# Performance work log

Hardware: AMD Instinct MI355X
Metric: run time of the kernel (lower is better)

Reference implementation:

```python
"""Hybrid diffusion / flow-matching backbone: 4 interleaved layers over latent tokens with a context prefix.

Layer i uses token mixer (i mod 2): 0 = differential attention with 2-D axial rotary positions,
1 = short gated convolution (LFM2 style). Every layer is followed by a gated ConvFFN.
All sub-layers are pre-RMSNorm and adaLN-modulated (shift, scale, gate from SiLU(cond) through a
per-layer linear map), with plain residual adds. There is one final RMSNorm.
Context tokens pass through the same layer weights, are modulated by c_ctx, and read only
context tokens. Latent queries attend in one softmax to all latent keys plus all context keys.

Inputs : x (BATCH, SEQ, D_MODEL), c (BATCH, D_MODEL), ctx (BATCH, CTX_LEN, D_MODEL), c_ctx (D_MODEL,)
         plus stacked per-layer weights (see setup_inputs).
Output : (BATCH, SEQ, D_MODEL) latent stream after the final RMSNorm.
"""
import math
import jax, jax.numpy as jnp
from jax import lax

D_MODEL = 2048
BATCH = 2
SEQ = 8192
DEPTH = 4

GRID_W = 64
CTX_LEN = 256
N_MIXERS = 2
N_ATTN = (DEPTH + N_MIXERS - 1) // N_MIXERS
N_CONV = DEPTH // N_MIXERS
DIFF_HEADS = 8
HEAD_DIM = 128
V_HEAD_DIM = 2 * HEAD_DIM
QK_WIDTH = DIFF_HEADS * 2 * HEAD_DIM
V_WIDTH = DIFF_HEADS * V_HEAD_DIM
QKV_WIDTH = 2 * QK_WIDTH + V_WIDTH
ROPE_THETA = 10000.0
Q_BLOCK = 128
CONV_W = 3
D_FF = 5632
N_MOD = 6
EPS = 1e-6


def rmsnorm(x, gain=None):
    xf = x.astype(jnp.float32)
    y = (xf * lax.rsqrt(jnp.mean(xf * xf, axis=-1, keepdims=True) + EPS)).astype(x.dtype)
    return y if gain is None else y * gain


def adaln(cond, w_ada, b_ada):
    mod = jax.nn.silu(cond) @ w_ada + b_ada
    return jnp.split(mod, N_MOD, axis=-1)


def modulate(h, shift, scale):
    return h * (1.0 + scale) + shift


def dwconv3(x, w):
    xp = jnp.pad(x, ((0, 0), (1, 1), (0, 0)))
    return xp[:, :-2] * w[0] + xp[:, 1:-1] * w[1] + xp[:, 2:] * w[2]


def axial_rope_tables(n_tokens):
    rows = n_tokens // GRID_W
    row = jnp.repeat(jnp.arange(rows, dtype=jnp.float32), GRID_W)
    col = jnp.tile(jnp.arange(GRID_W, dtype=jnp.float32), rows)
    half = HEAD_DIM // 2
    inv_freq = 1.0 / (ROPE_THETA ** (jnp.arange(0, half, 2, dtype=jnp.float32) / half))
    ang_r = row[:, None] * inv_freq
    ang_c = col[:, None] * inv_freq
    return (jnp.cos(ang_r), jnp.sin(ang_r), jnp.cos(ang_c), jnp.sin(ang_c))


def _rot_half(x, cos, sin):
    x1, x2 = jnp.split(x, 2, axis=-1)
    return jnp.concatenate([x1 * cos - x2 * sin, x2 * cos + x1 * sin], axis=-1)


def apply_axial_rope(x, tables):
    cr, sr, cc, sc = [t[None, :, None, None, :].astype(x.dtype) for t in tables]
    xr, xcol = jnp.split(x, 2, axis=-1)
    return jnp.concatenate([_rot_half(xr, cr, sr), _rot_half(xcol, cc, sc)], axis=-1)


def diff_attn_core(q, k, v, lam):
    s = jnp.einsum('bqhid,bkhid->bhiqk', q, k) * (HEAD_DIM ** -0.5)
    p = jax.nn.softmax(s.astype(jnp.float32), axis=-1)
    a = p[:, :, 0] - lam * p[:, :, 1]
    return jnp.einsum('bhqk,bkhe->bqhe', a.astype(v.dtype), v)


def latent_diff_attn(q, k_all, v_all, lam):
    b, t = q.shape[0], q.shape[1]
    nb = t // Q_BLOCK
    qb = q.reshape(b, nb, Q_BLOCK, DIFF_HEADS, 2, HEAD_DIM).transpose(1, 0, 2, 3, 4, 5)
    out = lax.map(lambda qblk: diff_attn_core(qblk, k_all, v_all, lam), qb)
    return out.transpose(1, 0, 2, 3, 4).reshape(b, t, DIFF_HEADS, V_HEAD_DIM)


def diff_head_out(o, subln_gain, lam_init, w_o):
    o = rmsnorm(o, subln_gain) * (1.0 - lam_init)
    return o.reshape(o.shape[0], o.shape[1], V_WIDTH) @ w_o


def split_qk(y, t):
    b = y.shape[0]
    return y.reshape(b, t, DIFF_HEADS, 2, HEAD_DIM)


def diff_attn_mixer(hl, hc, w_qkv, w_o, lq1, lk1, lq2, lk2, subln_gain, lam_init, rope_tables, need_ctx_out):
    b, t = hl.shape[0], hl.shape[1]
    lc = hc.shape[1]
    lam = (jnp.exp(jnp.sum(lq1.astype(jnp.float32) * lk1.astype(jnp.float32)))
           - jnp.exp(jnp.sum(lq2.astype(jnp.float32) * lk2.astype(jnp.float32))) + lam_init)
    yl = hl @ w_qkv
    ql = apply_axial_rope(split_qk(yl[..., :QK_WIDTH], t), rope_tables)
    kl = apply_axial_rope(split_qk(yl[..., QK_WIDTH:2 * QK_WIDTH], t), rope_tables)
    vl = yl[..., 2 * QK_WIDTH:].reshape(b, t, DIFF_HEADS, V_HEAD_DIM)
    if need_ctx_out:
        yc = hc @ w_qkv
        qc = split_qk(yc[..., :QK_WIDTH], lc)
        kv_c = yc[..., QK_WIDTH:]
    else:
        kv_c = hc @ w_qkv[:, QK_WIDTH:]
    kc = split_qk(kv_c[..., :QK_WIDTH], lc)
    vc = kv_c[..., QK_WIDTH:].reshape(b, lc, DIFF_HEADS, V_HEAD_DIM)
    k_all = jnp.concatenate([kl, kc], axis=1)
    v_all = jnp.concatenate([vl, vc], axis=1)
    out_l = diff_head_out(latent_diff_attn(ql, k_all, v_all, lam), subln_gain, lam_init, w_o)
    out_c = None
    if need_ctx_out:
        out_c = diff_head_out(diff_attn_core(qc, kc, vc, lam), subln_gain, lam_init, w_o)
    return out_l, out_c


def short_conv_mixer(h, w_in, conv_w, w_out):
    y = h @ w_in
    gb, gc, xv = jnp.split(y, 3, axis=-1)
    return (gb * dwconv3(gc * xv, conv_w)) @ w_out


def conv_ffn(h, w_up, conv_w, w_down):
    u = dwconv3(h @ w_up, conv_w)
    g, v = jnp.split(u, 2, axis=-1)
    return (jax.nn.silu(g) * v) @ w_down


def setup_inputs(seed: int = 0) -> dict:
    key = jax.random.key(seed)
    ks = jax.random.split(key, 24)
    f32 = jnp.float32
    nrm = lambda k, shape, s: jax.random.normal(k, shape, f32) * s
    d = D_MODEL
    return {
        "x": nrm(ks[0], (BATCH, SEQ, d), 1.0),
        "c": nrm(ks[1], (BATCH, d), 1.0),
        "ctx": nrm(ks[2], (BATCH, CTX_LEN, d), 1.0),
        "c_ctx": nrm(ks[3], (d,), 1.0),
        "w_ada": nrm(ks[4], (DEPTH, d, N_MOD * d), 0.5 * d ** -0.5),
        "b_ada": nrm(ks[5], (DEPTH, N_MOD * d), 0.02),
        "attn_w_qkv": nrm(ks[6], (N_ATTN, d, QKV_WIDTH), d ** -0.5),
        "attn_w_o": nrm(ks[7], (N_ATTN, V_WIDTH, d), V_WIDTH ** -0.5),
        "attn_lambda_q1": nrm(ks[8], (N_ATTN, HEAD_DIM), 0.1),
        "attn_lambda_k1": nrm(ks[9], (N_ATTN, HEAD_DIM), 0.1),
        "attn_lambda_q2": nrm(ks[10], (N_ATTN, HEAD_DIM), 0.1),
        "attn_lambda_k2": nrm(ks[11], (N_ATTN, HEAD_DIM), 0.1),
        "attn_subln_gain": 1.0 + nrm(ks[12], (N_ATTN, V_HEAD_DIM), 0.02),
        "sconv_w_in": nrm(ks[13], (N_CONV, d, 3 * d), d ** -0.5),
        "sconv_conv": nrm(ks[14], (N_CONV, CONV_W, d), CONV_W ** -0.5),
        "sconv_w_out": nrm(ks[15], (N_CONV, d, d), d ** -0.5),
        "ffn_w_up": nrm(ks[16], (DEPTH, d, 2 * D_FF), d ** -0.5),
        "ffn_conv": nrm(ks[17], (DEPTH, CONV_W, 2 * D_FF), CONV_W ** -0.5),
        "ffn_w_down": nrm(ks[18], (DEPTH, D_FF, d), D_FF ** -0.5),
        "final_gain": 1.0 + nrm(ks[19], (d,), 0.02),
    }


def reference(x, c, ctx, c_ctx, w_ada, b_ada, attn_w_qkv, attn_w_o, attn_lambda_q1, attn_lambda_k1,
              attn_lambda_q2, attn_lambda_k2, attn_subln_gain, sconv_w_in, sconv_conv, sconv_w_out,
              ffn_w_up, ffn_conv, ffn_w_down, final_gain):
    n_tokens = x.shape[1]
    rope_tables = axial_rope_tables(n_tokens)
    last_attn = max(i for i in range(DEPTH) if i % N_MIXERS == 0)
    xl, xc = x, ctx
    for i in range(DEPTH):
        ctx_update = i < last_attn
        ctx_read = i <= last_attn and i % N_MIXERS == 0
        sh1, sc1, g1, sh2, sc2, g2 = [m[:, None, :] for m in adaln(c, w_ada[i], b_ada[i])]
        hl = modulate(rmsnorm(xl), sh1, sc1)
        if ctx_update or ctx_read:
            csh1, csc1, cg1, csh2, csc2, cg2 = adaln(c_ctx, w_ada[i], b_ada[i])
            hc = modulate(rmsnorm(xc), csh1, csc1)
        if i % N_MIXERS == 0:
            a = i // N_MIXERS
            lam_init = 0.8 - 0.6 * math.exp(-0.3 * i)
            yl, yc = diff_attn_mixer(hl, hc, attn_w_qkv[a], attn_w_o[a], attn_lambda_q1[a], attn_lambda_k1[a],
                                     attn_lambda_q2[a], attn_lambda_k2[a], attn_subln_gain[a], lam_init,
                                     rope_tables, ctx_update)
        else:
            j = i // N_MIXERS
            yl = short_conv_mixer(hl, sconv_w_in[j], sconv_conv[j], sconv_w_out[j])
            if ctx_update:
                yc = short_conv_mixer(hc, sconv_w_in[j], sconv_conv[j], sconv_w_out[j])
        xl = xl + g1 * yl
        xl = xl + g2 * conv_ffn(modulate(rmsnorm(xl), sh2, sc2), ffn_w_up[i], ffn_conv[i], ffn_w_down[i])
        if ctx_update:
            xc = xc + cg1 * yc
            xc = xc + cg2 * conv_ffn(modulate(rmsnorm(xc), csh2, csc2), ffn_w_up[i], ffn_conv[i], ffn_w_down[i])
    return rmsnorm(xl, final_gain)
```

## Files before the change

### kernel.hip

```cpp
#include <hip/hip_runtime.h>
#include <hip/hip_bf16.h>
#include <cstdio>
#include <cstdint>

#ifndef MK_PER_PHASE
#define MK_PER_PHASE 0
#endif

constexpr int DM = 2048, NBATCH = 2, SEQ = 8192, CTXL = 256, DEPTH = 4;
constexpr int ROWS_B = SEQ + CTXL;
constexpr int R = NBATCH * ROWS_B;
constexpr int PAN_B = ROWS_B / 256;
constexpr int NPAN = R / 256;
constexpr int QKVW = 6144, DFF = 5632, UPW = 2 * DFF, NMODW = 6 * DM;
constexpr float EPS = 1e-6f;
constexpr int NWAVES = 8;

__constant__ float INV_FREQ[32] = {1.f, 0.749894202f, 0.562341332f, 0.421696514f, 0.316227764f, 0.237137392f, 0.177827939f, 0.133352146f, 0.100000001f, 0.0749894157f, 0.0562341288f,
    0.0421696492f, 0.0316227786f, 0.0237137359f, 0.0177827943f, 0.0133352149f, 0.00999999978f, 0.00749894232f, 0.00562341325f, 0.00421696482f, 0.00316227786f, 0.00237137382f, 0.00177827943f,
    0.00133352145f, 0.00100000005f, 0.000749894185f, 0.000562341302f, 0.000421696546f, 0.000316227786f, 0.000237137385f, 0.00017782794f, 0.00013335215f};

__device__ __forceinline__ int opaque_tid(int wid_s) { int t = wid_s * 64 + (int)__builtin_amdgcn_mbcnt_hi(~0u, __builtin_amdgcn_mbcnt_lo(~0u, 0u)); asm volatile("" : "+v"(t)); return t; }

template <int X> __device__ __forceinline__ float swz_xor(float v) { return __builtin_bit_cast(float, __builtin_amdgcn_ds_swizzle(__builtin_bit_cast(int, v), (X << 10) | 0x1f)); }
__device__ __forceinline__ float half_sum32(float v) { v += swz_xor<1>(v); v += swz_xor<2>(v); v += swz_xor<4>(v); v += swz_xor<8>(v); v += swz_xor<16>(v); return v; }

namespace pg8 {
#define PG8_LAS __attribute__((address_space(3)))
typedef unsigned short bf16_t;
typedef short bf16x8 __attribute__((ext_vector_type(8)));
typedef float f32x4 __attribute__((ext_vector_type(4)));
typedef float f32x2 __attribute__((ext_vector_type(2)));
typedef unsigned u32x4 __attribute__((ext_vector_type(4)));
constexpr int BM = 256, BK = 64, HALF = 128, HTB = HALF * BK * 2  , STAGE_BYTES = 8 * HTB, NXCD = 8;

__host__ __device__ __forceinline__ int lds_byte(int r, int c) { const int st = (r >> 4) * 2 + (c >> 5), rr = r & 15, cc = c & 31, ob = rr * 64 + cc * 2; return st * 1024 + (ob ^ (((ob >> 9) & 1) << 5)); }
__host__ __device__ __forceinline__ void stage_rc(int b, int& R_, int& C_) { const int st = b / 1024, sb = b % 1024, swz = sb ^ (((sb >> 9) & 1) << 5); R_ = (st >> 1) * 16 + swz / 64; C_ = (st & 1) * 32 + (swz % 64) / 2; }
__host__ __device__ __forceinline__ int perm32(int rho) { const int n = rho >> 4, i = rho & 15; return 8 * (i >> 2) + 4 * n + (i & 3); }

struct Unit { int pm, pn, k0, nt, kpart, swap, part, pnb; };
struct Gemm { const bf16_t* A; const bf16_t* Bt; int K; };

struct PanelOrder {
    int nM, nN, nwg, G, c, ktiles, cfg;
    __device__ __forceinline__ void init(int nM_, int nN_, int G_, int c_, int skip_, int ktiles_, int ksplit_ = 0, int wgm_ = 4, int vswap_ = 0) { nM = nM_; nN = nN_; nwg = nM * nN; G = G_; c = c_; ktiles = ktiles_; cfg = skip_ | (ksplit_ << 4) | (wgm_ << 8) | (vswap_ << 16); }
    __device__ __forceinline__ bool next(int i, Unit& u) const {
        const int skip = cfg & 15, ksplit = (cfg >> 4) & 15, WGM = (cfg >> 8) & 255, vswap = cfg >> 16;
        const long L = (long)i * G + c;
        if (L >= nwg) { const int sidx = (int)(L - nwg); if (sidx >= 2 * nN * ksplit) return false;
            const int ts = sidx / ksplit, kp = sidx % ksplit, per = ktiles / ksplit;
            u.pm = (ts < nN) ? 32 : 65; u.pn = (ts < nN) ? ts : ts - nN; u.k0 = kp * per; u.nt = per; u.kpart = kp; u.swap = (vswap && u.pn >= vswap) ? 1 : 0; u.part = 0; u.pnb = u.pn; return true; }
        int wgid = (int)L; { const int q = nwg / NXCD, r = nwg % NXCD, xcd = wgid % NXCD, off = wgid / NXCD; wgid = (xcd < r ? xcd * (q + 1) : r * (q + 1) + (xcd - r) * q) + off; }
        const int nig = WGM * nN, gid = wgid / nig, fm = gid * WGM, gsz = (nM - fm) < WGM ? (nM - fm) : WGM;
        int pm = fm + ((wgid % nig) % gsz); u.pn = (wgid % nig) / gsz;
        if (skip) pm += (pm >= 32) ? 1 : 0;
        u.pm = pm; u.k0 = 0; u.nt = ktiles; u.kpart = -1; u.swap = (vswap && u.pn >= vswap) ? 1 : 0; u.part = 0; u.pnb = u.pn; return true;
    }
    __device__ __forceinline__ void a_ready(const Unit&) const {}
    __device__ __forceinline__ void done(const Unit&) const {}
};

struct QkvOrder {
    int G, c;
    __device__ __forceinline__ static void map(int nN, int L, int& pm, int& pn) {
        const int nwg = 64 * nN; int wgid = L; { const int q = nwg / NXCD, xcd = wgid % NXCD, off = wgid / NXCD; wgid = xcd * q + off; }
        const int nig = 4 * nN; pm = (wgid / nig) * 4 + ((wgid % nig) & 3); pn = (wgid % nig) >> 2; pm += (pm >= 32) ? 1 : 0;
    }
    __device__ __forceinline__ bool next(int i, Unit& u) const {
        u.k0 = 0; u.nt = DM / 128; u.kpart = -1;
        const int nq = (1024 - c + G - 1) / G, nv = (512 - c + G - 1) / G;
        if (i < nq) { map(16, i * G + c, u.pm, u.pn); u.swap = 0; u.part = 0; u.pnb = u.pn; return true; }
        i -= nq;
        if (i < 2 * nv) { int pn; map(8, (i >> 1) * G + c, u.pm, pn); u.pn = 16 + pn; u.swap = 1; u.part = 1 + (i & 1); u.pnb = u.pn + ((i & 1) ? 8 : 0); return true; }
        i -= 2 * nv;
        for (int x = c; x < 48; x += G) {
            const int nu = (x < 32) ? 1 : 2;
            if (i < nu) { if (x < 32) { u.pm = (x < 16) ? 32 : 65; u.pn = x & 15; u.swap = 0; u.part = 0; u.pnb = u.pn; }
                          else { const int y = x - 32; u.pm = (y < 8) ? 32 : 65; u.pn = 16 + (y & 7); u.swap = 1; u.part = 1 + i; u.pnb = u.pn + (i ? 8 : 0); }
                          return true; }
            i -= nu; }
        return false;
    }
    __device__ __forceinline__ void a_ready(const Unit&) const {}
    __device__ __forceinline__ void done(const Unit&) const {}
};

__device__ __forceinline__ unsigned cvt_pk_bf16(float lo, float hi) { unsigned r; asm volatile("v_cvt_pk_bf16_f32 %0, %1, %2" : "=v"(r) : "v"(lo), "v"(hi)); return r; }

struct EpiStoreBf16 {
    static constexpr bool PERM = true, AFTER_DRAIN = false, SIMPLE_STORE = true;
    bf16_t* O; int ldc;
    __device__ __forceinline__ void operator()(const f32x4 (&acc)[2][2][4][2], const Unit& u, int wr, int wc, int fr, int fq) const {
        const int row0 = u.pm * BM + wr * 64 + fr; const int col0 = u.pn * BM + wc * 32 + 8 * fq;
#pragma unroll
        for (int ai = 0; ai < 2; ++ai)
#pragma unroll
            for (int m = 0; m < 4; ++m) { bf16_t* rowp = O + (size_t)(row0 + ai * HALF + m * 16) * ldc + col0;
#pragma unroll
                for (int bj = 0; bj < 2; ++bj) { const f32x4 v0 = acc[ai][bj][m][0], v1 = acc[ai][bj][m][1];
                    u32x4 w; w.x = cvt_pk_bf16(v0[0], v0[1]); w.y = cvt_pk_bf16(v0[2], v0[3]); w.z = cvt_pk_bf16(v1[0], v1[1]); w.w = cvt_pk_bf16(v1[2], v1[3]);
                    *(u32x4*)(rowp + bj * HALF) = w; } }
    }
};
__device__ __forceinline__ unsigned pk4_fp8(float a, float b, float c, float d) {
    int w = __builtin_amdgcn_cvt_pk_fp8_f32(a, b, 0, false); w = __builtin_amdgcn_cvt_pk_fp8_f32(c, d, w, true); return (unsigned)w; }
typedef unsigned u32x2 __attribute__((ext_vector_type(2)));
struct EpiQKV {
    static constexpr bool PERM = true, AFTER_DRAIN = false, SIMPLE_STORE = true;
    unsigned char* Q8; const float* rope; unsigned char* KT; unsigned char* VT; int wid0;
    __device__ __forceinline__ void operator()(const f32x4 (&acc)[2][2][4][2], const Unit& u, int wr_, int wc_, int fr_, int fq_) const {
        const int tid_ = opaque_tid(wid0), wid_ = __builtin_amdgcn_readfirstlane(tid_ >> 6), lane_ = tid_ & 63, wr = wid_ >> 2, wc = wid_ & 3, fr = lane_ & 15, fq = lane_ >> 4;
        (void)wr_; (void)wc_; (void)fr_; (void)fq_;
        const int pp = u.pm % PAN_B, bb = u.pm / PAN_B;
        if (u.swap) {
            const int hh_ = u.pn - 16;
#pragma unroll
            for (int ai = 0; ai < 2; ++ai)
#pragma unroll
                for (int m = 0; m < 4; ++m) { const int vc = ai * HALF + wr * 64 + m * 16 + fr, cb = vc >> 5, nn = vc & 31;
#pragma unroll
                    for (int bj = 0; bj < 2; ++bj) { const int jt = pp * 4 + 2 * bj + (wc >> 1), f = wc & 1;
                        unsigned char* img = VT + ((size_t)((bb * 8 + hh_) * 132 + jt) * 16384 + (size_t)(cb * 2048 + f * 1024 + 4 * fq));
                        const f32x4 v0 = acc[ai][bj][m][0], v1 = acc[ai][bj][m][1];
                        constexpr float IW = 1.f / 64.f;
                        *(unsigned*)(img + nn * 16) = pk4_fp8(v0[0] * IW, v0[1] * IW, v0[2] * IW, v0[3] * IW);
                        *(unsigned*)(img + (nn + 32) * 16) = pk4_fp8(v1[0] * IW, v1[1] * IW, v1[2] * IW, v1[3] * IW); } }
            return; }
        const bool do_rope = (pp != 32);
        const int t0 = pp * 256 + wr * 64 + fr; const int f0 = 16 * (wc & 1) + 4 * fq;
        const int cl = wc * 32 + 8 * fq;
#pragma unroll
        for (int ai = 0; ai < 2; ++ai)
#pragma unroll
            for (int m = 0; m < 4; ++m) { const int rowu = u.pm * BM + ai * HALF + wr * 64 + m * 16 + fr;
                const int jt = pp * 4 + 2 * ai + wr, kr = 16 * m + fr;
                f32x4 cs0 = (f32x4){1.f, 0.f, 1.f, 0.f}, cs1 = cs0;
                if (do_rope) { const int t = t0 + ai * HALF + m * 16; const int pos = (wc < 2) ? (t >> 6) : (t & 63);
                    const f32x4* cp = (const f32x4*)(rope + (size_t)(pos * 32 + f0) * 2); cs0 = cp[0]; cs1 = cp[1]; }
#pragma unroll
                for (int bj = 0; bj < 2; ++bj) { const f32x4 v0 = acc[ai][bj][m][0], v1 = acc[ai][bj][m][1];
                    const float a0 = v0[0] * cs0[0] - v0[1] * cs0[1], a1 = v0[1] * cs0[0] + v0[0] * cs0[1];
                    const float a2 = v0[2] * cs0[2] - v0[3] * cs0[3], a3 = v0[3] * cs0[2] + v0[2] * cs0[3];
                    const float b0 = v1[0] * cs1[0] - v1[1] * cs1[1], b1 = v1[1] * cs1[0] + v1[0] * cs1[1];
                    const float b2 = v1[2] * cs1[2] - v1[3] * cs1[3], b3 = v1[3] * cs1[2] + v1[2] * cs1[3];
                    constexpr float SQC = 0.3570958286295132f / 64.f;
                    u32x2 w; w.x = pk4_fp8(a0 * SQC, a1 * SQC, a2 * SQC, a3 * SQC); w.y = pk4_fp8(b0 * SQC, b1 * SQC, b2 * SQC, b3 * SQC);
                    unsigned char* dst;
                    if (u.pn < 8) dst = Q8 + (size_t)rowu * DM + u.pn * BM + bj * HALF + cl;
                    else { const int hs = (u.pn - 8) * 2 + bj;
                        dst = KT + ((size_t)((bb * 16 + hs) * 132 + jt) * 8192 + (size_t)((((kr >> 5) * 2 + (cl >> 6)) * 2 + ((cl >> 4) & 1)) * 1024 + ((kr & 31) + 32 * ((cl >> 5) & 1)) * 16 + (cl & 15))); }
                    *(u32x2*)dst = w; } }
    }
};
struct EpiResidual {
    static constexpr bool PERM = false, AFTER_DRAIN = false, SIMPLE_STORE = false;
    float* X; const float* gate3; int gstride; const float* xin; const float* cin; float* slab; const float* zeros;
    __device__ __forceinline__ void operator()(const f32x4 (&acc)[2][2][4][2], const Unit& u, int wr, int wc, int fr, int fq) const {
        const int pp = u.pm % PAN_B, bb = u.pm / PAN_B; const int set = (pp == 32) ? 2 : bb;
        const float* g = gate3 + (size_t)set * gstride;
        const int col0 = u.pn * BM + wc * 32 + 4 * fq;
        f32x4 gv[2][2];
#pragma unroll
        for (int bj = 0; bj < 2; ++bj)
#pragma unroll
            for (int n = 0; n < 2; ++n) gv[bj][n] = *(const f32x4*)(g + col0 + bj * HALF + n * 16);
        const bool part = u.kpart >= 0;
        float* dstb = part ? slab + ((size_t)u.kpart * 512 + (size_t)bb * 256) * DM : X + (size_t)u.pm * BM * DM;
        const float* srcb = part ? zeros : (xin ? ((pp == 32) ? cin + (size_t)bb * CTXL * DM : xin + (size_t)(bb * SEQ + pp * 256) * DM) : X + (size_t)u.pm * BM * DM);
        const size_t sstr = part ? 0 : DM;
#pragma unroll
        for (int ai = 0; ai < 2; ++ai)
#pragma unroll
            for (int m = 0; m < 4; ++m) { const int rr = ai * HALF + wr * 64 + m * 16 + fr; float* rowp = dstb + (size_t)rr * DM + col0; const float* rowb = srcb + (size_t)rr * sstr + col0;
#pragma unroll
                for (int bj = 0; bj < 2; ++bj)
// ... 224 lines not shown
            PG8_WAIT_L(8); PG8_BAR; PG8_WAIT_L(0); PG8_MMA(0, 0, At, B0); PG8_BAR; PG8_SCHED;
            PG8_LDB(B1, 0, 1); PG8_STAGE(PG8_SB(0, 0), b2, voffB);
            PG8_BAR; PG8_WAIT_L(0); PG8_MMA(0, 1, At, B1); PG8_BAR;
            PG8_LDA(At, 0, 1); PG8_STAGE(PG8_SA(0, 0), a2, voffA);
            PG8_BAR; PG8_WAIT_L(0); PG8_MMA(1, 0, At, B0); PG8_BAR; PG8_SCHED;
            PG8_STAGE(PG8_SB(0, 1), b2 + hstep, voffB);
            PG8_WAIT_V(6); PG8_BAR; PG8_MMA(1, 1, At, B1); PG8_BAR;
            PG8_LDB(B0, 1, 0); PG8_SCHED; PG8_LDA(At, 1, 0); PG8_STAGE(PG8_SA(0, 1), a2 + hstep, voffA);
            PG8_WAIT_L(8); PG8_BAR; PG8_WAIT_L(0); PG8_MMA(0, 0, At, B0); PG8_BAR; PG8_SCHED;
            PG8_LDB(B1, 1, 1); PG8_STAGE(PG8_SB(1, 0), b3, voffB);
            PG8_BAR; PG8_WAIT_L(0); PG8_MMA(0, 1, At, B1); PG8_BAR;
            PG8_LDA(At, 1, 1); PG8_STAGE(PG8_SA(1, 0), a3, voffA);
            PG8_BAR; PG8_WAIT_L(0); PG8_MMA(1, 0, At, B0); PG8_BAR; PG8_SCHED;
            PG8_STAGE(PG8_SB(1, 1), b3 + hstep, voffB);
            PG8_WAIT_V(6); PG8_BAR; PG8_MMA(1, 1, At, B1); PG8_BAR;
            }
        }
        if constexpr (ALIGN_EPI) { if (wr == 0) PG8_BAR; }
        if constexpr (!Epi::AFTER_DRAIN) { if (cur.part != 1) E(acc, cur, wr, wc, fr, fq);
            S.done(cur); }
        if (!has_next) break;
        if (nxt.part != 2)
#pragma unroll
        for (int a = 0; a < 2; ++a)
#pragma unroll
            for (int b = 0; b < 2; ++b)
#pragma unroll
                for (int m = 0; m < 4; ++m)
#pragma unroll
                    for (int n = 0; n < 2; ++n) acc[a][b][m][n] = (f32x4){0.f, 0.f, 0.f, 0.f};
        cur = nxt; cA = nA; cB = nB; ++ui; nt = cur.nt;
        if constexpr (ALIGN_EPI) { if (wr == 1) PG8_BAR; }
    }
    PG8_WAIT_V(0);
    if constexpr (!ALIGN_EPI) { if (wr == 0) PG8_BAR; }
    PG8_BAR;
#undef PG8_SA
#undef PG8_SB
#undef PG8_STAGE
#undef PG8_LDA
#undef PG8_LDB
#undef PG8_MMA
#undef PG8_WAIT_V
#undef PG8_WAIT_L
#undef PG8_BAR
#undef PG8_SCHED
}
}

namespace att {
using bf16 = __hip_bfloat16;
constexpr int D = 128, NW = 8, QBLK = 32, KVBLK = 64;
constexpr float SCALE = 0.088388347648318440f;
constexpr float THR = 8.f;
constexpr int LDQ = QKVW, LDK = QKVW, LDO = 2048;
constexpr size_t SHM_V = KVBLK * D * 2, SHM_K = KVBLK * D * 2, SHM_ATTN = 2 * SHM_V + 2 * SHM_K + NW * 64 * 4;
using bf16x8 = __attribute__((ext_vector_type(8))) short;
using s16x4  = __attribute__((ext_vector_type(4))) short;
using f32x16 = __attribute__((ext_vector_type(16))) float;
using u32x4  = __attribute__((ext_vector_type(4))) unsigned;
#define KSWZ(row, colB) ((row) * 256 + ((colB) ^ (((row) & 7) << 4)))
#define SBAR() __builtin_amdgcn_sched_barrier(0)
__device__ __forceinline__ int crow(int r, int hi) { return (r & 3) + 8 * (r >> 2) + 4 * hi; }
__device__ __forceinline__ unsigned cvtpk(float lo, float hi) { unsigned r; asm volatile("v_cvt_pk_bf16_f32 %0, %1, %2" : "=v"(r) : "v"(lo), "v"(hi)); return r; }
__device__ __forceinline__ bf16x8 ld8(const bf16* p) { return *reinterpret_cast<const bf16x8*>(p); }

__device__ __forceinline__ void partialSM(f32x16& p0, f32x16& p1, float& m_reg, float& mn, float& alpha) {
  constexpr float C = SCALE * 1.4426950408889634f;
  float pmax = p0[0];
#pragma unroll
  for (int r = 1; r < 16; ++r) pmax = fmaxf(pmax, p0[r]);
#pragma unroll
  for (int r = 0; r < 16; ++r) pmax = fmaxf(pmax, p1[r]);
  { auto rr = __builtin_amdgcn_permlane32_swap(__float_as_uint(pmax), __float_as_uint(pmax), false, false);
    pmax = fmaxf(__uint_as_float(rr[0]), __uint_as_float(rr[1])); }
  if (__builtin_expect(__all(pmax - m_reg <= THR / SCALE), 1)) { mn = m_reg; alpha = 1.f; }
  else { mn = fmaxf(m_reg, pmax); alpha = __builtin_amdgcn_exp2f((m_reg - mn) * C); m_reg = mn; }
  float mnC = -mn * C;
#pragma unroll
  for (int r = 0; r < 16; ++r) p0[r] = fmaf(p0[r], C, mnC);
#pragma unroll
  for (int r = 0; r < 16; ++r) p1[r] = fmaf(p1[r], C, mnC);
#pragma unroll
  for (int r = 0; r < 16; ++r) p0[r] = __builtin_amdgcn_exp2f(p0[r]);
}
__device__ __forceinline__ void finishSM(f32x16& p0, f32x16& p1, float alpha, float& l_reg, bf16x8& pa0, bf16x8& pa1, bf16x8& pa2, bf16x8& pa3) {
#pragma unroll
  for (int r = 0; r < 16; ++r) p1[r] = __builtin_amdgcn_exp2f(p1[r]);
  float ps = 0;
#pragma unroll
  for (int r = 0; r < 16; ++r) ps += p0[r];
#pragma unroll
  for (int r = 0; r < 16; ++r) ps += p1[r];
  { auto rr = __builtin_amdgcn_permlane32_swap(__float_as_uint(ps), __float_as_uint(ps), false, false);
    ps = __uint_as_float(rr[0]) + __uint_as_float(rr[1]); }
  l_reg = l_reg * alpha + ps;
#define PK4(P, BASE, OUT) do { unsigned a0 = cvtpk(P[BASE + 0], P[BASE + 1]), a1 = cvtpk(P[BASE + 2], P[BASE + 3]);   \
    unsigned b0 = cvtpk(P[BASE + 4], P[BASE + 5]), b1 = cvtpk(P[BASE + 6], P[BASE + 7]);                              \
    auto r0 = __builtin_amdgcn_permlane32_swap(a0, b0, false, false); auto r1 = __builtin_amdgcn_permlane32_swap(a1, b1, false, false); \
    u32x4 w = {r0[0], r1[0], r0[1], r1[1]}; OUT = *reinterpret_cast<bf16x8*>(&w); } while (0)
  PK4(p0, 0, pa0); PK4(p0, 8, pa1); PK4(p1, 0, pa2); PK4(p1, 8, pa3);
#undef PK4
}
__device__ __forceinline__ void qkt(f32x16& p0, f32x16& p1, const bf16* Ks, const bf16x8* qr, int r32, int hi) {
  p0 = f32x16{}; p1 = f32x16{};
  bf16x8 kb[16];
#define KFRAG(d0_, h_) (*reinterpret_cast<const bf16x8*>((const char*)Ks + KSWZ((h_) * 32 + r32, ((d0_) * 16 + hi * 8) * 2)))
#pragma unroll
  for (int d0 = 0; d0 < 2; ++d0) { kb[2 * d0] = KFRAG(d0, 0); kb[2 * d0 + 1] = KFRAG(d0, 1); }
  SBAR();
#pragma unroll
  for (int d0 = 0; d0 < 8; ++d0) {
    p0 = __builtin_amdgcn_mfma_f32_32x32x16_bf16(kb[2 * d0], qr[d0], p0, 0, 0, 0);
    p1 = __builtin_amdgcn_mfma_f32_32x32x16_bf16(kb[2 * d0 + 1], qr[d0], p1, 0, 0, 0);
    if (d0 < 6) { kb[2 * (d0 + 2)] = KFRAG(d0 + 2, 0); kb[2 * (d0 + 2) + 1] = KFRAG(d0 + 2, 1); }
    SBAR();
  }
#undef KFRAG
}
__device__ __forceinline__ int v_st(int k, int c) { const int kk = (k & ~0xC) | ((k & 4) << 1) | ((k & 8) >> 1); return ((kk >> 3) * 4 + (c >> 5)) * 512 + ((kk & 7) * 32 + (c & 31)) * 2; }
__device__ __forceinline__ int v_rd_base(int lane) { return ((lane & 3) << 3) | (((lane >> 2) & 3) << 6) | (((lane >> 4) & 1) << 5) | (((lane >> 5) & 1) << 8); }
constexpr int v_rd_off(int d0, int ks, int half) { return d0 * 512 + ks * 4096 + half * 2048; }
template <int OFF> __device__ __forceinline__ s16x4 tr_read(int vb) {
  s16x4 r; asm volatile("ds_read_b64_tr_b16 %0, %1 offset:%2" : "=&v"(r) : "v"(vb), "i"(OFF) : "memory"); return r;
}
template <int D0> __device__ __forceinline__ void pv_one(f32x16& od, int vb, bf16x8 pa0, bf16x8 pa1, bf16x8 pa2, bf16x8 pa3) {
  const s16x4 l0 = tr_read<v_rd_off(D0, 0, 0)>(vb), h0 = tr_read<v_rd_off(D0, 0, 1)>(vb), l1 = tr_read<v_rd_off(D0, 1, 0)>(vb), h1 = tr_read<v_rd_off(D0, 1, 1)>(vb);
  const s16x4 l2 = tr_read<v_rd_off(D0, 2, 0)>(vb), h2 = tr_read<v_rd_off(D0, 2, 1)>(vb), l3 = tr_read<v_rd_off(D0, 3, 0)>(vb), h3 = tr_read<v_rd_off(D0, 3, 1)>(vb);
  asm volatile("s_waitcnt lgkmcnt(0)" ::: "memory"); SBAR();
#define PK(L, H) (bf16x8){L[0], L[1], L[2], L[3], H[0], H[1], H[2], H[3]}
  od = __builtin_amdgcn_mfma_f32_32x32x16_bf16(pa0, PK(l0, h0), od, 0, 0, 0);
  od = __builtin_amdgcn_mfma_f32_32x32x16_bf16(pa1, PK(l1, h1), od, 0, 0, 0);
  od = __builtin_amdgcn_mfma_f32_32x32x16_bf16(pa2, PK(l2, h2), od, 0, 0, 0);
  od = __builtin_amdgcn_mfma_f32_32x32x16_bf16(pa3, PK(l3, h3), od, 0, 0, 0);
#undef PK
}
__device__ __forceinline__ void pv_d0(f32x16* o, int vb, bf16x8 pa0, bf16x8 pa1, bf16x8 pa2, bf16x8 pa3) {
  pv_one<0>(o[0], vb, pa0, pa1, pa2, pa3); pv_one<1>(o[1], vb, pa0, pa1, pa2, pa3); pv_one<2>(o[2], vb, pa0, pa1, pa2, pa3); pv_one<3>(o[3], vb, pa0, pa1, pa2, pa3);
}
__device__ __forceinline__ unsigned pk4_fp8(float a, float b, float c, float d) { int w = __builtin_amdgcn_cvt_pk_fp8_f32(a, b, 0, false); w = __builtin_amdgcn_cvt_pk_fp8_f32(c, d, w, true); return (unsigned)w; }
constexpr int KB_BYTES = 8192, VB_BYTES = 16384, LDS_KOFF = 0, LDS_VOFF = 2 * KB_BYTES, LDS_WSOFF = 131072;
#define WAIT_BAR0() asm volatile("s_waitcnt vmcnt(0) lgkmcnt(0)\n\ts_barrier" ::: "memory")
typedef int v8i __attribute__((ext_vector_type(8)));
typedef int v4i __attribute__((ext_vector_type(4)));
constexpr float THR8L = 4.328f;
__device__ __forceinline__ void attn_unit_v256(const unsigned char* __restrict__ Qb, const unsigned char* __restrict__ Kh, const unsigned char* __restrict__ Vh, float* Ob, int seq, char* lds,
                                               int mode, const float* O1b, unsigned short* AOb, float lam, const float* gain, float gmul, int wid0) {
  const int tid = opaque_tid(wid0), wid = __builtin_amdgcn_readfirstlane(tid >> 6), lane = tid & 63, r32 = lane & 31, hi = lane >> 5;
  typedef __attribute__((address_space(3))) unsigned char* lptr;
  const lptr l3 = (lptr)lds;
  float* ws = (float*)(lds + LDS_WSOFF) + wid * 64; float* li_l = ws; float* al_l = ws + 32;
  const char* kg = (const char*)Kh + wid * 1024 + lane * 16; const char* vg = (const char*)Vh + wid * 1024 + lane * 16;
#define LDSP(off_) ((__attribute__((address_space(3))) unsigned*)(l3 + (off_)))
#define DMA_TILE(t, buf) do { const char* kt_ = kg + (size_t)(t) * KB_BYTES; const char* vt_ = vg + (size_t)(t) * VB_BYTES; \
      __builtin_amdgcn_global_load_lds((const unsigned*)kt_, LDSP(LDS_KOFF + (buf) * KB_BYTES + wid * 1024), 16, 0, 0); \
      __builtin_amdgcn_global_load_lds((const unsigned*)vt_, LDSP(LDS_VOFF + (buf) * VB_BYTES + wid * 1024), 16, 0, 0); \
      __builtin_amdgcn_global_load_lds((const unsigned*)(vt_ + 8192), LDSP(LDS_VOFF + (buf) * VB_BYTES + 8192 + wid * 1024), 16, 0, 0); } while (0)
  DMA_TILE(0, 0);
  float m_reg = 0.f, l_reg = 0; f32x16 o[8] = {};
  v8i qf[2];
  { const unsigned char* Qw = Qb + (size_t)(wid * QBLK + r32) * DM + hi * 32;
#pragma unroll
    for (int ds = 0; ds < 2; ++ds) { const v4i a = *(const v4i*)(Qw + ds * 64), b = *(const v4i*)(Qw + ds * 64 + 16); qf[ds] = (v8i){a[0], a[1], a[2], a[3], b[0], b[1], b[2], b[3]}; } }
#define RESC8(a) do { if (__any((a) < 1.f)) { if (hi == 0) al_l[r32] = (a); asm volatile("s_waitcnt lgkmcnt(0)" ::: "memory"); \
    _Pragma("unroll") for (int d = 0; d < 8; ++d) _Pragma("unroll") for (int r = 0; r < 16; ++r) o[d][r] *= al_l[crow(r, hi)]; } } while (0)
#define LD16(off_) (*(const __attribute__((address_space(3))) v4i*)(l3 + (off_)))
#define CAT8(a_, b_) ((v8i){a_[0], a_[1], a_[2], a_[3], b_[0], b_[1], b_[2], b_[3]})
  f32x16 p0, p1; float al; const int NT = seq / KVBLK;
  if (wid >= 4) __builtin_amdgcn_s_setprio(1);
#define ATT_STEP(j_, CUR) do { \
    WAIT_BAR0(); \
    if ((j_) + 1 < NT) DMA_TILE((j_) + 1, (CUR) ^ 1); \
    const int kbase = LDS_KOFF + (CUR) * KB_BYTES + lane * 16; \
    { const float base = 4.0f - m_reg; \
_Pragma("unroll") \
      for (int r = 0; r < 16; ++r) { p0[r] = base; p1[r] = base; } } \
_Pragma("unroll") \
    for (int ds = 0; ds < 2; ++ds) { \
      { const v4i a = LD16(kbase + ((0 * 2 + ds) * 2 + 0) * 1024), b = LD16(kbase + ((0 * 2 + ds) * 2 + 1) * 1024); \
        p0 = __builtin_amdgcn_mfma_scale_f32_32x32x64_f8f6f4(CAT8(a, b), qf[ds], p0, 0, 0, 0, 0, 0, 0); } \
      { const v4i a = LD16(kbase + ((1 * 2 + ds) * 2 + 0) * 1024), b = LD16(kbase + ((1 * 2 + ds) * 2 + 1) * 1024); \
        p1 = __builtin_amdgcn_mfma_scale_f32_32x32x64_f8f6f4(CAT8(a, b), qf[ds], p1, 0, 0, 0, 0, 0, 0); } } \
    { float pmax = p0[0]; \
_Pragma("unroll") \
      for (int r = 1; r < 16; ++r) pmax = fmaxf(pmax, p0[r]); \
_Pragma("unroll") \
      for (int r = 0; r < 16; ++r) pmax = fmaxf(pmax, p1[r]); \
      { auto rr = __builtin_amdgcn_permlane32_swap(__float_as_uint(pmax), __float_as_uint(pmax), false, false); \
        pmax = fmaxf(__uint_as_float(rr[0]), __uint_as_float(rr[1])); } \
      const float pm = pmax - 4.0f; \
      al = 1.f; \
      if (__builtin_expect((j_) == 0 || __any(pm > THR8L), 0)) { \
        const float dl = ((j_) == 0) ? pm : fmaxf(pm, 0.f); \
_Pragma("unroll") \
        for (int r = 0; r < 16; ++r) { p0[r] -= dl; p1[r] -= dl; } \
        m_reg += dl; al = ((j_) == 0) ? 1.f : __builtin_amdgcn_exp2f(-dl); } \
      float ps = 0.f; \
_Pragma("unroll") \
      for (int r = 0; r < 16; ++r) { p0[r] = __builtin_amdgcn_exp2f(p0[r]); ps += p0[r]; } \
_Pragma("unroll") \
      for (int r = 0; r < 16; ++r) { p1[r] = __builtin_amdgcn_exp2f(p1[r]); ps += p1[r]; } \
      { auto rr = __builtin_amdgcn_permlane32_swap(__float_as_uint(ps), __float_as_uint(ps), false, false); \
        ps = __uint_as_float(rr[0]) + __uint_as_float(rr[1]); } \
      l_reg = l_reg * al + ps; } \
    v8i pf; \
_Pragma("unroll") \
    for (int w = 0; w < 4; ++w) { pf[w] = (int)pk4_fp8(p0[4 * w], p0[4 * w + 1], p0[4 * w + 2], p0[4 * w + 3]); pf[4 + w] = (int)pk4_fp8(p1[4 * w], p1[4 * w + 1], p1[4 * w + 2], p1[4 * w + 3]); } \
    RESC8(al); \
    const int vbase = LDS_VOFF + (CUR) * VB_BYTES + lane * 16; \
_Pragma("unroll") \
    for (int cb = 0; cb < 8; ++cb) { const v4i a = LD16(vbase + cb * 2048), b = LD16(vbase + cb * 2048 + 1024); \
      o[cb] = __builtin_amdgcn_mfma_scale_f32_32x32x64_f8f6f4(pf, CAT8(a, b), o[cb], 0, 0, 0, 0, 0, 0); } \
  } while (0)
  for (int j = 0; j < NT; j += 2) { ATT_STEP(j, 0); ATT_STEP(j + 1, 1); }
#undef ATT_STEP
#undef LD16
#undef CAT8
  __builtin_amdgcn_s_setprio(0);
  if (hi == 0) li_l[r32] = l_reg; asm volatile("s_waitcnt lgkmcnt(0)" ::: "memory");
  float rli[16];
#pragma unroll
  for (int r = 0; r < 16; ++r) rli[r] = __builtin_amdgcn_rcpf(li_l[crow(r, hi)]);
#pragma unroll
  for (int d0 = 0; d0 < 8; ++d0) {
#pragma unroll
    for (int r = 0; r < 16; ++r) o[d0][r] *= rli[r];
    asm volatile("" : "+v"(o[d0])); }
  if (mode == 0) {
    float* Ow = Ob + (long)(wid * QBLK + 4 * hi) * LDO + r32;
#pragma unroll
    for (int r = 0; r < 16; ++r) { float* rp = Ow + (long)((r & 3) + 8 * (r >> 2)) * LDO;
#pragma unroll
      for (int d0 = 0; d0 < 8; ++d0) rp[d0 * 32] = o[d0][r]; }
  } else {
    const float* O1w = O1b + (long)(wid * QBLK + 4 * hi) * LDO + r32; float ssq[16];
#pragma unroll
    for (int rb = 0; rb < 16; rb += 4) { float o1[4][8];
#pragma unroll
      for (int rr = 0; rr < 4; ++rr) { const int r = rb + rr; const float* rp = O1w + (long)((r & 3) + 8 * (r >> 2)) * LDO;
#pragma unroll
        for (int d0 = 0; d0 < 8; ++d0) o1[rr][d0] = __hip_atomic_load(rp + d0 * 32, __ATOMIC_RELAXED, __HIP_MEMORY_SCOPE_AGENT); }
#pragma unroll
      for (int rr = 0; rr < 4; ++rr) { const int r = rb + rr; float q = 0.f;
#pragma unroll
        for (int d0 = 0; d0 < 8; ++d0) { const float d = o1[rr][d0] - lam * o[d0][r]; q += d * d; }
        ssq[r] = q; }
      asm volatile("" ::: "memory"); }
#pragma unroll
    for (int r = 0; r < 16; ++r) { float v = ssq[r];
      v = half_sum32(v);
      ssq[r] = 1.0f / sqrtf(v * (1.f / 256.f) + 1e-6f); }
    float gl[8];
#pragma unroll
    for (int d0 = 0; d0 < 8; ++d0) gl[d0] = gain[d0 * 32 + r32] * gmul;
    unsigned short* Aw = AOb + (long)(wid * QBLK + 4 * hi) * 2048 + r32;
#pragma unroll
    for (int rb = 0; rb < 16; rb += 4) { float o1[4][8];
#pragma unroll
      for (int rr = 0; rr < 4; ++rr) { const int r = rb + rr; const float* rp = O1w + (long)((r & 3) + 8 * (r >> 2)) * LDO;
#pragma unroll
        for (int d0 = 0; d0 < 8; ++d0) o1[rr][d0] = __hip_atomic_load(rp + d0 * 32, __ATOMIC_RELAXED, __HIP_MEMORY_SCOPE_AGENT); }
#pragma unroll
      for (int rr = 0; rr < 4; ++rr) { const int r = rb + rr; unsigned short* ap = Aw + (long)((r & 3) + 8 * (r >> 2)) * 2048;
#pragma unroll
        for (int d0 = 0; d0 < 8; ++d0) ap[d0 * 32] = (unsigned short)(cvtpk((o1[rr][d0] - lam * o[d0][r]) * ssq[r] * gl[d0], 0.f) & 0xffffu); }
      asm volatile("" ::: "memory"); }
  }
  WAIT_BAR0();
#undef DMA_TILE
#undef LDSP
#undef RESC8
}
#undef WAIT_BAR0
#undef KSWZ
#undef SBAR
}

constexpr size_t MiB = 1u << 20;
constexpr size_t WS_CTL = 0, CTL_ZERO_BYTES = 64 * 1024;
constexpr size_t WS_MOD = 1 * MiB;
constexpr size_t WS_ROPE = 2 * MiB;
constexpr size_t WS_WQKV = 4 * MiB;
constexpr size_t WS_WO = WS_WQKV + 48 * MiB;
constexpr size_t WS_WIN = WS_WO + 16 * MiB;
constexpr size_t WS_WOUT = WS_WIN + 48 * MiB;
constexpr size_t WS_WUP = WS_WOUT + 16 * MiB;
constexpr size_t WS_WDN = WS_WUP + 176 * MiB;
constexpr size_t WS_X = WS_WDN + 88 * MiB;
constexpr size_t WS_H = WS_X + 132 * MiB;
constexpr size_t WS_C = WS_H + 66 * MiB;
constexpr size_t WS_QKV = WS_C;
constexpr size_t WS_OP = WS_C + 198 * MiB;
constexpr size_t WS_KT = WS_OP + 132 * MiB;
constexpr size_t WS_VT = WS_KT + 66 * MiB;
constexpr size_t WS_Y = WS_C;
constexpr size_t WS_ACT = WS_C + 363 * MiB;
constexpr size_t WS_YE = WS_ACT + 182 * MiB;
constexpr size_t WS_SLAB = WS_YE + 12 * MiB;
constexpr size_t WS_PE = WS_SLAB + 16 * MiB;
constexpr size_t WS_END = WS_PE + 4 * MiB;
static_assert((size_t)R * UPW * 2 <= 363 * MiB && (size_t)R * DFF * 2 <= 182 * MiB && (size_t)R * 4096 * 4 <= 264 * MiB && (size_t)R * QKVW * 2 <= 198 * MiB, "ws map");
static_assert(WS_OP + 264 * MiB <= WS_END, "ws map");

constexpr int CW_BAR = 1024;

constexpr int RING_BYTES = 131072;
constexpr int LDS_BYTES = 147456;
constexpr int MISC_OFF = 146432;

#define GAS __attribute__((address_space(1)))
#define LAS __attribute__((address_space(3)))
typedef unsigned short bf16r;
typedef unsigned v4u __attribute__((ext_vector_type(4)));
typedef unsigned v2u __attribute__((ext_vector_type(2)));
typedef float f32x4 __attribute__((ext_vector_type(4)));
typedef GAS unsigned gu32;
#define RLX_AGENT __ATOMIC_RELAXED, __HIP_MEMORY_SCOPE_AGENT
__device__ __forceinline__ unsigned pk2(float lo, float hi) { unsigned r; asm volatile("v_cvt_pk_bf16_f32 %0, %1, %2" : "=v"(r) : "v"(lo), "v"(hi)); return r; }
__device__ __forceinline__ float bf_lo(unsigned w) { return __uint_as_float(w << 16); }
__device__ __forceinline__ float bf_hi(unsigned w) { return __uint_as_float(w & 0xffff0000u); }
__device__ __forceinline__ float wave_sum(float v) {
    v = half_sum32(v);
    const auto rr = __builtin_amdgcn_permlane32_swap(__float_as_uint(v), __float_as_uint(v), false, false);
    return __uint_as_float(rr[0]) + __uint_as_float(rr[1]);
}

#define XB_TMO      128
#define XB_XCNT(j)  (256  + 64 * (j))
#define XB_XSUB(j)  (1280 + 64 * (j))
#define XB_XGEN(j)  (2304 + 64 * (j))
#define XB_TOP      3328
#define XB_TOPGEN   3392
#define XCD_BAR_WORDS 3456
#define XB_SPIN_CAP (1u << 18)
__device__ __forceinline__ unsigned xb_ld(unsigned* p)              { return __hip_atomic_load(p, __ATOMIC_RELAXED, __HIP_MEMORY_SCOPE_AGENT); }
__device__ __forceinline__ unsigned xb_add(unsigned* p, unsigned v) { return __hip_atomic_fetch_add(p, v, __ATOMIC_RELAXED, __HIP_MEMORY_SCOPE_AGENT); }
__device__ __forceinline__ unsigned xb_xcc_id() { return (unsigned)__builtin_amdgcn_s_getreg((3 << 11) | 20) & 0xFu; }
#define XB_SPIN(cond, bar) do { unsigned _sp = 0; while (cond) { __builtin_amdgcn_s_sleep(1); \
    if ((++_sp & 255u) == 0u) { if (xb_ld(&(bar)[XB_TMO])) break; if (_sp > XB_SPIN_CAP) { atomicAdd(&(bar)[XB_TMO], 1u); break; } } } } while (0)
struct XcdBarrier { unsigned* bar; unsigned x; volatile LAS unsigned* st; };
__device__ __forceinline__ XcdBarrier xcd_barrier_post(unsigned* bar, volatile LAS unsigned* st) {
    XcdBarrier b; b.bar = bar; b.x = xb_xcc_id(); b.st = st;
    if (threadIdx.x == 0) (void)xb_add(&bar[XB_XCNT(b.x)], 1u);
    return b;
}
__device__ __forceinline__ void xcd_barrier_complete(unsigned* bar, unsigned x, unsigned& nloc, unsigned& nx) {
    const unsigned G = gridDim.x * gridDim.y * gridDim.z;
    unsigned sum, cnt, mine, sp = 0u;
    for (;;) {
        sum = 0u; cnt = 0u; mine = 0u;
#pragma unroll
        for (unsigned j = 0; j < 16; ++j) { const unsigned c = xb_ld(&bar[XB_XCNT(j)]); sum += c; cnt += (c > 0u) ? 1u : 0u; }
        if (sum == G) { mine = xb_ld(&bar[XB_XCNT(x)]); break; }
        __builtin_amdgcn_s_sleep(1);
        if ((++sp & 255u) == 0u) { if (xb_ld(&bar[XB_TMO])) break; if (sp > XB_SPIN_CAP) { atomicAdd(&bar[XB_TMO], 1u); break; } }
    }
    nloc = mine > 0u ? mine : 1u; nx = cnt > 0u ? cnt : 1u;
}
__device__ __forceinline__ void xcd_barrier(const XcdBarrier& b) {
    asm volatile("s_waitcnt vmcnt(0)" ::: "memory");
    __syncthreads();
    if (threadIdx.x == 0) {
        unsigned* bar = b.bar; unsigned bx = b.x;
        asm volatile("" : "+s"(bx));
        __builtin_amdgcn_s_waitcnt(0);
        unsigned nloc = b.st[0], nx = b.st[1];
        if (nloc == 0u) { xcd_barrier_complete(bar, bx, nloc, nx); b.st[0] = nloc; b.st[1] = nx; }
        const unsigned old = xb_add(&bar[XB_XSUB(bx)], 1u);
// ... 437 lines not shown
```

Before: 8.782 ms.

## Software-pipeline PV behind QK in half the attention waves with 4-slot V buffers

```diff
diff --git a/kernel.hip b/kernel.hip
--- a/kernel.hip
+++ b/kernel.hip
@@ -20,7 +20,7 @@
     0.0421696492f, 0.0316227786f, 0.0237137359f, 0.0177827943f, 0.0133352149f, 0.00999999978f, 0.00749894232f, 0.00562341325f, 0.00421696482f, 0.00316227786f, 0.00237137382f, 0.00177827943f,
     0.00133352145f, 0.00100000005f, 0.000749894185f, 0.000562341302f, 0.000421696546f, 0.000316227786f, 0.000237137385f, 0.00017782794f, 0.00013335215f};
 
-__device__ __forceinline__ int opaque_tid(int wid_s) { int t = wid_s * 64 + (int)__builtin_amdgcn_mbcnt_hi(~0u, __builtin_amdgcn_mbcnt_lo(~0u, 0u)); asm volatile("" : "+v"(t)); return t; }
+__device__ __forceinline__ int opaque_tid(int wid_s) { int t; asm volatile("v_mbcnt_lo_u32_b32 %0, -1, 0\n\tv_mbcnt_hi_u32_b32 %0, -1, %0" : "=v"(t)); return wid_s * 64 + t; }
 
 template <int X> __device__ __forceinline__ float swz_xor(float v) { return __builtin_bit_cast(float, __builtin_amdgcn_ds_swizzle(__builtin_bit_cast(int, v), (X << 10) | 0x1f)); }
 __device__ __forceinline__ float half_sum32(float v) { v += swz_xor<1>(v); v += swz_xor<2>(v); v += swz_xor<4>(v); v += swz_xor<8>(v); v += swz_xor<16>(v); return v; }
@@ -551,11 +551,11 @@
   float* ws = (float*)(lds + LDS_WSOFF) + wid * 64; float* li_l = ws; float* al_l = ws + 32;
   const char* kg = (const char*)Kh + wid * 1024 + lane * 16; const char* vg = (const char*)Vh + wid * 1024 + lane * 16;
 #define LDSP(off_) ((__attribute__((address_space(3))) unsigned*)(l3 + (off_)))
-#define DMA_TILE(t, buf) do { const char* kt_ = kg + (size_t)(t) * KB_BYTES; const char* vt_ = vg + (size_t)(t) * VB_BYTES; \
-      __builtin_amdgcn_global_load_lds((const unsigned*)kt_, LDSP(LDS_KOFF + (buf) * KB_BYTES + wid * 1024), 16, 0, 0); \
-      __builtin_amdgcn_global_load_lds((const unsigned*)vt_, LDSP(LDS_VOFF + (buf) * VB_BYTES + wid * 1024), 16, 0, 0); \
-      __builtin_amdgcn_global_load_lds((const unsigned*)(vt_ + 8192), LDSP(LDS_VOFF + (buf) * VB_BYTES + 8192 + wid * 1024), 16, 0, 0); } while (0)
-  DMA_TILE(0, 0);
+#define DMA_TILE(t, kbuf, vbuf) do { const char* kt_ = kg + (size_t)(t) * KB_BYTES; const char* vt_ = vg + (size_t)(t) * VB_BYTES; \
+      __builtin_amdgcn_global_load_lds((const unsigned*)kt_, LDSP(LDS_KOFF + (kbuf) * KB_BYTES + wid * 1024), 16, 0, 0); \
+      __builtin_amdgcn_global_load_lds((const unsigned*)vt_, LDSP(LDS_VOFF + (vbuf) * VB_BYTES + wid * 1024), 16, 0, 0); \
+      __builtin_amdgcn_global_load_lds((const unsigned*)(vt_ + 8192), LDSP(LDS_VOFF + (vbuf) * VB_BYTES + 8192 + wid * 1024), 16, 0, 0); } while (0)
+  DMA_TILE(0, 0, 0);
   float m_reg = 0.f, l_reg = 0; f32x16 o[8] = {};
   v8i qf[2];
   { const unsigned char* Qw = Qb + (size_t)(wid * QBLK + r32) * DM + hi * 32;
@@ -566,11 +566,9 @@
 #define LD16(off_) (*(const __attribute__((address_space(3))) v4i*)(l3 + (off_)))
 #define CAT8(a_, b_) ((v8i){a_[0], a_[1], a_[2], a_[3], b_[0], b_[1], b_[2], b_[3]})
   f32x16 p0, p1; float al; const int NT = seq / KVBLK;
-  if (wid >= 4) __builtin_amdgcn_s_setprio(1);
-#define ATT_STEP(j_, CUR) do { \
-    WAIT_BAR0(); \
-    if ((j_) + 1 < NT) DMA_TILE((j_) + 1, (CUR) ^ 1); \
-    const int kbase = LDS_KOFF + (CUR) * KB_BYTES + lane * 16; \
+#define ATT_TOP(j_, SL) do { WAIT_BAR0(); if ((j_) + 1 < NT) DMA_TILE((j_) + 1, ((SL) + 1) & 1, ((SL) + 1) & 3); } while (0)
+#define ATT_QK(KS) do { \
+    const int kbase = LDS_KOFF + (KS) * KB_BYTES + lane * 16; \
     { const float base = 4.0f - m_reg; \
 _Pragma("unroll") \
       for (int r = 0; r < 16; ++r) { p0[r] = base; p1[r] = base; } } \
@@ -579,7 +577,8 @@
       { const v4i a = LD16(kbase + ((0 * 2 + ds) * 2 + 0) * 1024), b = LD16(kbase + ((0 * 2 + ds) * 2 + 1) * 1024); \
         p0 = __builtin_amdgcn_mfma_scale_f32_32x32x64_f8f6f4(CAT8(a, b), qf[ds], p0, 0, 0, 0, 0, 0, 0); } \
       { const v4i a = LD16(kbase + ((1 * 2 + ds) * 2 + 0) * 1024), b = LD16(kbase + ((1 * 2 + ds) * 2 + 1) * 1024); \
-        p1 = __builtin_amdgcn_mfma_scale_f32_32x32x64_f8f6f4(CAT8(a, b), qf[ds], p1, 0, 0, 0, 0, 0, 0); } } \
+        p1 = __builtin_amdgcn_mfma_scale_f32_32x32x64_f8f6f4(CAT8(a, b), qf[ds], p1, 0, 0, 0, 0, 0, 0); } } } while (0)
+#define ATT_SM(j_, PF) do { \
     { float pmax = p0[0]; \
 _Pragma("unroll") \
       for (int r = 1; r < 16; ++r) pmax = fmaxf(pmax, p0[r]); \
@@ -602,17 +601,30 @@
       { auto rr = __builtin_amdgcn_permlane32_swap(__float_as_uint(ps), __float_as_uint(ps), false, false); \
         ps = __uint_as_float(rr[0]) + __uint_as_float(rr[1]); } \
       l_reg = l_reg * al + ps; } \
-    v8i pf; \
 _Pragma("unroll") \
-    for (int w = 0; w < 4; ++w) { pf[w] = (int)pk4_fp8(p0[4 * w], p0[4 * w + 1], p0[4 * w + 2], p0[4 * w + 3]); pf[4 + w] = (int)pk4_fp8(p1[4 * w], p1[4 * w + 1], p1[4 * w + 2], p1[4 * w + 3]); } \
-    RESC8(al); \
-    const int vbase = LDS_VOFF + (CUR) * VB_BYTES + lane * 16; \
+    for (int w = 0; w < 4; ++w) { PF[w] = (int)pk4_fp8(p0[4 * w], p0[4 * w + 1], p0[4 * w + 2], p0[4 * w + 3]); PF[4 + w] = (int)pk4_fp8(p1[4 * w], p1[4 * w + 1], p1[4 * w + 2], p1[4 * w + 3]); } \
+    RESC8(al); } while (0)
+#define ATT_PV(PF, VS) do { \
+    const int vbase = LDS_VOFF + (VS) * VB_BYTES + lane * 16; \
 _Pragma("unroll") \
     for (int cb = 0; cb < 8; ++cb) { const v4i a = LD16(vbase + cb * 2048), b = LD16(vbase + cb * 2048 + 1024); \
-      o[cb] = __builtin_amdgcn_mfma_scale_f32_32x32x64_f8f6f4(pf, CAT8(a, b), o[cb], 0, 0, 0, 0, 0, 0); } \
-  } while (0)
-  for (int j = 0; j < NT; j += 2) { ATT_STEP(j, 0); ATT_STEP(j + 1, 1); }
-#undef ATT_STEP
+      o[cb] = __builtin_amdgcn_mfma_scale_f32_32x32x64_f8f6f4(PF, CAT8(a, b), o[cb], 0, 0, 0, 0, 0, 0); } } while (0)
+#define STEP_A(j_, SL) do { ATT_TOP(j_, SL); v8i pf; ATT_QK((SL) & 1); ATT_SM(j_, pf); ATT_PV(pf, SL); } while (0)
+#define STEP_B(j_, SL) do { ATT_TOP(j_, SL); if ((j_) > 0) ATT_PV(pfb, ((SL) + 3) & 3); ATT_QK((SL) & 1); ATT_SM(j_, pfb); } while (0)
+  if (wid < 4) {
+    __builtin_amdgcn_s_setprio(1);
+    for (int j = 0; j < NT; j += 4) { STEP_A(j, 0); STEP_A(j + 1, 1); STEP_A(j + 2, 2); STEP_A(j + 3, 3); }
+  } else {
+    v8i pfb = {};
+    for (int j = 0; j < NT; j += 4) { STEP_B(j, 0); STEP_B(j + 1, 1); STEP_B(j + 2, 2); STEP_B(j + 3, 3); }
+    ATT_PV(pfb, 3);
+  }
+#undef STEP_A
+#undef STEP_B
+#undef ATT_TOP
+#undef ATT_QK
+#undef ATT_SM
+#undef ATT_PV
 #undef LD16
 #undef CAT8
   __builtin_amdgcn_s_setprio(0);
```

Result: no change. 8.696 ms (-1.0%).
